# Kernel tuning notes

Measured on AMD Instinct MI355X. Metric: run time of the kernel, lower is better.

Reference implementation:

```python
"""Hybrid decoder block: multi-head latent attention (MLA) and an S5-style diagonal
complex state-space layer run in parallel on the same RMS-normalised input. They are
merged by per-channel sigmoid gates computed from that input, followed by one output
projection, then a dense SwiGLU FFN and a final RMSNorm.

Learned meta tokens are prepended to every sequence and dropped from the output.

Inputs:  x (BATCH, SEQ, D_MODEL) float32 plus parameters (see setup_inputs).
Output:  (BATCH, SEQ, D_MODEL).
"""
import math
import jax, jax.numpy as jnp
from jax import lax

D_MODEL = 2048
BATCH = 2
SEQ = 4096
DEPTH = 1

N_META = 16
EPS = 1e-6
MLA_HEADS = 16
Q_LORA = 512
KV_LORA = 512
QK_NOPE = 128
QK_ROPE = 64
V_HEAD = 128
ROPE_THETA = 10000.0
Q_BLOCK = 128
SSM_WIDTH = 1024
SSM_GROUP = 16
SSM_GROUPS = SSM_WIDTH // SSM_GROUP
SSM_STATE = 64
DT_MIN = 1e-3
DT_MAX = 1e-1
N_BRANCH = 2
D_FF = -(-8 * D_MODEL // (3 * 256)) * 256
OFF_Q = Q_LORA
OFF_KV = OFF_Q + KV_LORA
OFF_KR = OFF_KV + QK_ROPE
OFF_U = OFF_KR + SSM_WIDTH
IN_WIDTH = OFF_U + N_BRANCH * D_MODEL


def rms_norm(x, g):
    xf = x.astype(jnp.float32)
    y = xf * lax.rsqrt(jnp.mean(xf * xf, axis=-1, keepdims=True) + EPS)
    return y.astype(x.dtype) * g.astype(x.dtype)


def rope_tables(length):
    half = QK_ROPE // 2
    freqs = ROPE_THETA ** (-jnp.arange(half, dtype=jnp.float32) / half)
    ang = jnp.arange(length, dtype=jnp.float32)[:, None] * freqs[None, :]
    return jnp.cos(ang), jnp.sin(ang)


def apply_rope(x, cos, sin):
    half = QK_ROPE // 2
    x1, x2 = x[..., :half], x[..., half:]
    c, s = cos.astype(x.dtype), sin.astype(x.dtype)
    return jnp.concatenate([x1 * c - x2 * s, x2 * c + x1 * s], axis=-1)


def mla_attention(q_nope, q_rope, k_nope, k_rope, v):
    length = q_nope.shape[1]
    scale = (QK_NOPE + QK_ROPE) ** -0.5
    outs = []
    for start in range(0, length, Q_BLOCK):
        end = min(start + Q_BLOCK, length)
        s = (jnp.einsum('bqhd,bkhd->bhqk', q_nope[:, start:end], k_nope[:, :end])
             + jnp.einsum('bqhr,bkr->bhqk', q_rope[:, start:end], k_rope[:, :end]))
        s = s.astype(jnp.float32) * scale
        q_pos = jnp.arange(start, end)[:, None]
        k_pos = jnp.arange(end)[None, :]
        s = jnp.where(k_pos <= q_pos, s, -jnp.inf)
        p = jax.nn.softmax(s, axis=-1).astype(v.dtype)
        outs.append(jnp.einsum('bhqk,bkhd->bqhd', p, v[:, :end]))
    return jnp.concatenate(outs, axis=1)


def s5_scan(u, lam_re, lam_im, log_step, b_re, b_im, c_re, c_im, d):
    f32 = jnp.float32
    step = jnp.exp(log_step.astype(f32))[:, None]
    lr, li = lam_re.astype(f32), lam_im.astype(f32)
    mag = jnp.exp(lr * step)
    ab_re, ab_im = mag * jnp.cos(li * step), mag * jnp.sin(li * step)
    den = lr * lr + li * li
    nr, ni = ab_re - 1.0, ab_im
    coef_re = (nr * lr + ni * li) / den
    coef_im = (ni * lr - nr * li) / den
    br, bi = b_re.astype(f32), b_im.astype(f32)
    bb_re = coef_re[..., None] * br - coef_im[..., None] * bi
    bb_im = coef_re[..., None] * bi + coef_im[..., None] * br
    uf = u.astype(f32)
    bu_re = jnp.einsum('blgp,gnp->blgn', uf, bb_re)
    bu_im = jnp.einsum('blgp,gnp->blgn', uf, bb_im)
    a_re = jnp.broadcast_to(ab_re, bu_re.shape)
    a_im = jnp.broadcast_to(ab_im, bu_im.shape)

    def combine(e1, e2):
        a1r, a1i, b1r, b1i = e1
        a2r, a2i, b2r, b2i = e2
        return (a2r * a1r - a2i * a1i,
                a2r * a1i + a2i * a1r,
                a2r * b1r - a2i * b1i + b2r,
                a2r * b1i + a2i * b1r + b2i)

    _, _, x_re, x_im = lax.associative_scan(combine, (a_re, a_im, bu_re, bu_im), axis=1)
    y = (jnp.einsum('blgn,gpn->blgp', x_re, c_re.astype(f32))
         - jnp.einsum('blgn,gpn->blgp', x_im, c_im.astype(f32))
         + d.astype(f32) * uf)
    return y


def setup_inputs(seed: int = 0) -> dict:
    key = jax.random.key(seed)
    ks = jax.random.split(key, 32)
    f32 = jnp.float32
    nrm = lambda k, shape, scale: jax.random.normal(k, shape, f32) * scale
    gain = lambda k, shape: 1.0 + 0.02 * jax.random.normal(k, shape, f32)
    G, N, P = SSM_GROUPS, SSM_STATE, SSM_GROUP
    lam_re = -0.5 * jnp.exp(0.05 * jax.random.normal(ks[9], (DEPTH, G, N), f32))
    lam_im = jnp.broadcast_to(math.pi * jnp.arange(N, dtype=f32), (DEPTH, G, N))
    log_step = jax.random.uniform(ks[10], (DEPTH, G), f32, math.log(DT_MIN), math.log(DT_MAX))
    return {
        "x": nrm(ks[0], (BATCH, SEQ, D_MODEL), 1.0),
        "meta_tokens": nrm(ks[1], (N_META, D_MODEL), 1.0),
        "norm_mix": gain(ks[2], (DEPTH, D_MODEL)),
        "w_in": nrm(ks[3], (DEPTH, D_MODEL, IN_WIDTH), D_MODEL ** -0.5),
        "norm_q": gain(ks[4], (DEPTH, Q_LORA)),
        "w_q_up": nrm(ks[5], (DEPTH, Q_LORA, MLA_HEADS * (QK_NOPE + QK_ROPE)), Q_LORA ** -0.5),
        "norm_kv": gain(ks[6], (DEPTH, KV_LORA)),
        "w_kv_up": nrm(ks[7], (DEPTH, KV_LORA, MLA_HEADS * (QK_NOPE + V_HEAD)), KV_LORA ** -0.5),
        "w_attn_proj": nrm(ks[8], (DEPTH, MLA_HEADS * V_HEAD, D_MODEL), (MLA_HEADS * V_HEAD) ** -0.5),
        "ssm_lambda_re": lam_re,
        "ssm_lambda_im": lam_im,
        "ssm_log_step": log_step,
        "ssm_b_re": nrm(ks[11], (DEPTH, G, N, P), (2 * P) ** -0.5),
        "ssm_b_im": nrm(ks[12], (DEPTH, G, N, P), (2 * P) ** -0.5),
        "ssm_c_re": nrm(ks[13], (DEPTH, G, P, N), N ** -0.5),
        "ssm_c_im": nrm(ks[14], (DEPTH, G, P, N), N ** -0.5),
        "ssm_d": nrm(ks[15], (DEPTH, G, P), 1.0),
        "w_glu_val": nrm(ks[16], (DEPTH, SSM_WIDTH, D_MODEL), SSM_WIDTH ** -0.5),
        "w_glu_gate": nrm(ks[17], (DEPTH, SSM_WIDTH, D_MODEL), SSM_WIDTH ** -0.5),
        "w_out": nrm(ks[18], (DEPTH, D_MODEL, D_MODEL), D_MODEL ** -0.5),
        "norm_ffn": gain(ks[19], (DEPTH, D_MODEL)),
        "w_ffn_gate": nrm(ks[20], (DEPTH, D_MODEL, D_FF), D_MODEL ** -0.5),
        "w_ffn_up": nrm(ks[21], (DEPTH, D_MODEL, D_FF), D_MODEL ** -0.5),
        "w_ffn_down": nrm(ks[22], (DEPTH, D_FF, D_MODEL), D_FF ** -0.5),
        "norm_final": gain(ks[23], (D_MODEL,)),
    }


def reference(x, meta_tokens, norm_mix, w_in, norm_q, w_q_up, norm_kv, w_kv_up, w_attn_proj,
              ssm_lambda_re, ssm_lambda_im, ssm_log_step, ssm_b_re, ssm_b_im, ssm_c_re, ssm_c_im,
              ssm_d, w_glu_val, w_glu_gate, w_out, norm_ffn, w_ffn_gate, w_ffn_up, w_ffn_down,
              norm_final):
    bsz = x.shape[0]
    meta = jnp.broadcast_to(meta_tokens[None].astype(x.dtype), (bsz, N_META, D_MODEL))
    h = jnp.concatenate([meta, x], axis=1)
    length = h.shape[1]
    cos, sin = rope_tables(length)
    for l in range(DEPTH):
        n = rms_norm(h, norm_mix[l])
        z = n @ w_in[l]
        q_lat, kv_lat, k_r, u, gates = jnp.split(z, [OFF_Q, OFF_KV, OFF_KR, OFF_U], axis=-1)
        q = (rms_norm(q_lat, norm_q[l]) @ w_q_up[l]).reshape(bsz, length, MLA_HEADS, QK_NOPE + QK_ROPE)
        kv = (rms_norm(kv_lat, norm_kv[l]) @ w_kv_up[l]).reshape(bsz, length, MLA_HEADS, QK_NOPE + V_HEAD)
        q_nope = q[..., :QK_NOPE]
        q_rope = apply_rope(q[..., QK_NOPE:], cos[:, None, :], sin[:, None, :])
        k_nope, v = kv[..., :QK_NOPE], kv[..., QK_NOPE:]
        k_rope = apply_rope(k_r, cos, sin)
        attn = mla_attention(q_nope, q_rope, k_nope, k_rope, v).reshape(bsz, length, MLA_HEADS * V_HEAD)
        attn_out = attn @ w_attn_proj[l]
        y = s5_scan(u.reshape(bsz, length, SSM_GROUPS, SSM_GROUP),
                    ssm_lambda_re[l], ssm_lambda_im[l], ssm_log_step[l],
                    ssm_b_re[l], ssm_b_im[l], ssm_c_re[l], ssm_c_im[l], ssm_d[l])
        y = jax.nn.gelu(y.reshape(bsz, length, SSM_WIDTH).astype(h.dtype))
        ssm_out = (y @ w_glu_val[l]) * jax.nn.sigmoid(y @ w_glu_gate[l])
        g = gates.reshape(bsz, length, N_BRANCH, D_MODEL)
        mixed = jax.nn.sigmoid(g[:, :, 0]) * attn_out + jax.nn.sigmoid(g[:, :, 1]) * ssm_out
        h = h + mixed @ w_out[l]
        m = rms_norm(h, norm_ffn[l])
        h = h + (jax.nn.silu(m @ w_ffn_gate[l]) * (m @ w_ffn_up[l])) @ w_ffn_down[l]
    out = rms_norm(h, norm_final)
    return out[:, N_META:]
```

## Files before the change

kernel.hip:

```cpp
#include <hip/hip_runtime.h>
#include <cstdio>
#include <cstdint>

#define LAS __attribute__((address_space(3)))
#define GAS __attribute__((address_space(1)))
typedef unsigned short bf16;
typedef short bf16x8 __attribute__((ext_vector_type(8)));
typedef short s16x4 __attribute__((ext_vector_type(4)));
typedef float f32x2 __attribute__((ext_vector_type(2)));
typedef float f32x4 __attribute__((ext_vector_type(4)));
typedef float f32x16 __attribute__((ext_vector_type(16)));
typedef unsigned u32x2 __attribute__((ext_vector_type(2)));
typedef unsigned u32x4 __attribute__((ext_vector_type(4)));

#ifndef MK_SPLIT
#define MK_SPLIT 0
#endif

constexpr int DM = 2048, SEQ = 4096, NBATCH = 2, NMETA = 16, LTOT = SEQ + NMETA, LPAD = 4160;
constexpr int MTOK = NBATCH * SEQ;
constexpr int MROWS = MTOK + 256;
constexpr int NH = 16, DQK = 192, DNOPE = 128, DROPE = 64, DV = 128, QLORA = 512, KVLORA = 512;
constexpr int SSMW = 1024, NG = 64, NS = 64, TC = 16, NCH = SEQ / TC  , KY = 384, KS = 256;
constexpr int DFF = 5632, INW = 6208, NWIN = 6400;
constexpr float EPS = 1e-6f;
constexpr float QSCALE = 0.07216878364870322f * 1.4426950408889634f;
constexpr int NWAVES = 8;
constexpr int N_PHASES = 11;

constexpr size_t MiB = 1u << 20;
constexpr size_t WS_CTL = 0, CTL_ZERO_BYTES = 1 * MiB;
constexpr int CW_TMO = 0, CW_BAR = 4096;
constexpr size_t OFF_SSQ_Q = 64 * 1024, OFF_SSQ_KV = 128 * 1024, OFF_SSQ_H1 = 192 * 1024, OFF_SSQ_H2 = 256 * 1024;
constexpr size_t WS_RS1 = 1 * MiB;
constexpr size_t WS_CS = 1 * MiB + 64 * 1024;
constexpr size_t WS_APOW = 2 * MiB + 256 * 1024;
constexpr size_t WS_BBAR = 3 * MiB;
constexpr size_t WS_X0 = 3 * MiB + 512 * 1024;
constexpr size_t WS_UMETA = 3 * MiB + 576 * 1024;
constexpr size_t WS_WIN = 4 * MiB;
constexpr size_t WS_SLOC = 4 * MiB;
constexpr size_t WS_P = 4 * MiB;
constexpr size_t WS_H1B = 4 * MiB;
constexpr size_t WS_WQ = 29 * MiB;
constexpr size_t WS_WKV = 32 * MiB;
constexpr size_t WS_BTS = 36 * MiB;
constexpr size_t WS_BTY = 41 * MiB;
constexpr size_t WS_WGLU = 53 * MiB;
constexpr size_t WS_WAP = 61 * MiB;
constexpr size_t WS_F = 36 * MiB;
constexpr size_t WS_XB = 69 * MiB;
constexpr size_t WS_O = 69 * MiB;
constexpr size_t WS_UA = 102 * MiB;
constexpr size_t WS_MIXED = 102 * MiB;
constexpr size_t WS_QLAT = 126 * MiB;
constexpr size_t WS_Y = 126 * MiB;
constexpr size_t WS_KVLAT = 134 * MiB;
constexpr size_t WS_KR = 143 * MiB;
constexpr size_t WS_Q = 145 * MiB;
constexpr size_t WS_KN = 193 * MiB;
constexpr size_t WS_V = 226 * MiB;
constexpr size_t WS_WOUT = 170 * MiB;
constexpr size_t WS_WFFN = 178 * MiB;
constexpr size_t WS_WDOWN = 222 * MiB;
constexpr size_t WS_END = 259 * MiB;
static_assert(WS_WDOWN + (size_t)2048 * 5632 * 2 <= 244 * MiB && WS_V + (size_t)2 * 16 * 4160 * 128 * 2 <= WS_END, "ws map");
static_assert(WS_F + (size_t)8192 * 5632 * 2 <= WS_QLAT && WS_UA + (size_t)NG * 512 * KY * 2 <= WS_QLAT, "ws map 2");
// ... 91 lines not shown
    PG8_WAIT_V(6); PG8_BAR;
    for (;;) {
        const bool has_next = S.next(ui + 1, nxt);
        const char* nA = has_next ? nxt.A : cA; const char* nB = has_next ? nxt.B : cB; const unsigned nlda = has_next ? nxt.lda : lda, nldb = has_next ? nxt.ldb : ldb;
        const int nt = cur.nt;
        for (int t = 0; t < nt; t += 2) {
            const bool last = (t == nt - 2);
            const char* a1 = cA + (size_t)(t + 1) * kstep;
            const char* a2 = last ? nA : cA + (size_t)(t + 2) * kstep; const char* b2 = last ? nB : cB + (size_t)(t + 2) * kstep;
            const unsigned la2 = last ? nlda : lda, lb2 = last ? nldb : ldb;
            const char* a3 = a2 + kstep; const char* b3 = b2 + kstep;
            PG8_LDB(B0, 0, 0); PG8_LDB(B1, 0, 1); PG8_SCHED; PG8_LDA(At, 0, 0); PG8_STAGE(PG8_SA(1, 1), a1 + (size_t)HALF * lda, RA, lda);
            PG8_WAIT_V(8); PG8_WAIT_L(0); PG8_BAR; PG8_MMA(0, 0, At, B0); PG8_MMA(0, 1, At, B1); PG8_BAR; PG8_SCHED;
            PG8_LDA(At, 0, 1); PG8_STAGE(PG8_SB(0, 0), b2, RB, lb2); PG8_STAGE(PG8_SB(0, 1), b2 + (size_t)HALF * lb2, RB, lb2); PG8_STAGE(PG8_SA(0, 0), a2, RA, la2);
            PG8_WAIT_V(8); PG8_WAIT_L(0); PG8_BAR; PG8_MMA(1, 0, At, B0); PG8_MMA(1, 1, At, B1); PG8_BAR; PG8_SCHED;
            PG8_LDB(B0, 1, 0); PG8_LDB(B1, 1, 1); PG8_SCHED; PG8_LDA(At, 1, 0); PG8_STAGE(PG8_SA(0, 1), a2 + (size_t)HALF * la2, RA, la2);
            PG8_WAIT_V(8); PG8_WAIT_L(0); PG8_BAR; PG8_MMA(0, 0, At, B0); PG8_MMA(0, 1, At, B1); PG8_BAR; PG8_SCHED;
            PG8_LDA(At, 1, 1); PG8_STAGE(PG8_SB(1, 0), b3, RB, lb2); PG8_STAGE(PG8_SB(1, 1), b3 + (size_t)HALF * lb2, RB, lb2); PG8_STAGE(PG8_SA(1, 0), a3, RA, la2);
            PG8_WAIT_V(8); PG8_WAIT_L(0); PG8_BAR; PG8_MMA(1, 0, At, B0); PG8_MMA(1, 1, At, B1); PG8_BAR; PG8_SCHED;
        }
        if (wr == 0) PG8_BAR;
        E(acc, cur, wr, wc, fr, fq);
        if (!has_next) break;
#pragma unroll
        for (int a = 0; a < 2; ++a)
#pragma unroll
            for (int b = 0; b < 2; ++b)
#pragma unroll
                for (int m = 0; m < 4; ++m)
#pragma unroll
                    for (int n = 0; n < 2; ++n) acc[a][b][m][n] = (f32x4){0.f, 0.f, 0.f, 0.f};
        cur = nxt; cA = nA; cB = nB; lda = nlda; ldb = nldb; ++ui;
        if (wr == 1) PG8_BAR;
    }
    PG8_WAIT_V(0);
    PG8_BAR;
#undef PG8_SA
#undef PG8_SB
#undef PG8_STAGE
#undef PG8_LDA
#undef PG8_LDB
#undef PG8_MMA
#undef PG8_WAIT_V
#undef PG8_WAIT_L
#undef PG8_BAR
#undef PG8_SCHED
}
}
using pg8::Unit;

enum { K_QLAT = 0, K_KVLAT, K_U, K_GATES, K_KR, K_QN, K_QR, K_KV, K_SLOC, K_Y, K_GLU, K_AP, K_OUT, K_FFN, K_DOWN };

template <int PH> struct Epi {
    const Ptrs& P;
    __device__ __forceinline__ explicit Epi(const Ptrs& p) : P(p) {}
    __device__ __forceinline__ void operator()(f32x4 (&acc)[2][2][4][2], const Unit& u, int wr, int wc, int fr, int fq) const {
        const int kind = u.kind;
#pragma unroll
        for (int ai = 0; ai < 2; ++ai)
#pragma unroll
            for (int m = 0; m < 4; ++m) {
                const int rt = ai * 128 + wr * 64 + m * 16 + fr;
                const int row = u.pm * 256 + rt;
                const int c8 = wc * 32 + fq * 8;
                if constexpr (PH == 1) {
                    const float rs = P.rs1_()[row];
                    if (kind == K_QLAT || kind == K_KVLAT) {
                        bf16* dst = (kind == K_QLAT ? P.qlat_() : P.kvlat_()) + (size_t)row * 512 + (u.pn & 1) * 256 + c8;
                        float ss = 0.f;
#pragma unroll
                        for (int bj = 0; bj < 2; ++bj) { const f32x4 v0 = acc[ai][bj][m][0] * rs, v1 = acc[ai][bj][m][1] * rs;
                            ss += (v0[0] * v0[0] + v0[1] * v0[1]) + (v0[2] * v0[2] + v0[3] * v0[3]) + (v1[0] * v1[0] + v1[1] * v1[1]) + (v1[2] * v1[2] + v1[3] * v1[3]);
                            *(u32x4*)(dst + bj * 128) = pack8(v0, v1); }
                        ss += __shfl_xor(ss, 16); ss += __shfl_xor(ss, 32);
                        if (fq == 0) atomicAdd((kind == K_QLAT ? P.ssq_q_() : P.ssq_kv_()) + row, ss);
                    } else if (kind == K_U) {
#pragma unroll
                        for (int bj = 0; bj < 2; ++bj) { const f32x4 v0 = acc[ai][bj][m][0] * rs, v1 = acc[ai][bj][m][1] * rs;
                            const int chan = (u.pn - 4) * 256 + bj * 128 + c8;
                            if (u.pm < 32) { const int b = row >> 12, i = row & 4095, c = i >> 4, s = i & 15, g = chan >> 4, p0 = chan & 15;
                                *(u32x4*)(P.ua_() + ((size_t)(g * 512 + b * 256 + c) * KY + s * 16 + p0)) = pack8(v0, v1); }
                            else if (rt < NMETA) { *(f32x4*)(P.umeta_() + rt * 1024 + chan) = v0; *(f32x4*)(P.umeta_() + rt * 1024 + chan + 4) = v1; } }
                    } else if (kind == K_GATES) {
#pragma unroll
                        for (int bj = 0; bj < 2; ++bj) { f32x4 v0 = acc[ai][bj][m][0] * rs, v1 = acc[ai][bj][m][1] * rs;
#pragma unroll
                            for (int j = 0; j < 4; ++j) { v0[j] = fast_sigmoid(v0[j]); v1[j] = fast_sigmoid(v1[j]); }
                            *(u32x4*)(P.sg_() + (size_t)row * 4096 + (u.pn - 8) * 256 + bj * 128 + c8) = pack8(v0, v1); }
                    } else {
                        if (wc < 2) { const int jp = wc * 4 + fq; const bool real = u.pm < 32; const int pos = real ? NMETA + (row & 4095) : rt;
                            if (real || rt < NMETA) {
                                const f32x4 x1 = acc[ai][0][m][0] * rs, x2 = acc[ai][0][m][1] * rs;
                                const f32x4 cs0 = *(const f32x4*)(P.cs_() + (size_t)pos * 32 + jp * 4), cs1 = *(const f32x4*)(P.cs_() + (size_t)pos * 32 + jp * 4 + 2);
                                const f32x4 cc = {cs0[0], cs0[2], cs1[0], cs1[2]}, sn = {cs0[1], cs0[3], cs1[1], cs1[3]};
                                const f32x4 o1 = x1 * cc - x2 * sn, o2 = x2 * cc + x1 * sn;
                                u32x2 w1, w2; w1.x = cvt_pk_bf16(o1[0], o1[1]); w1.y = cvt_pk_bf16(o1[2], o1[3]); w2.x = cvt_pk_bf16(o2[0], o2[1]); w2.y = cvt_pk_bf16(o2[2], o2[3]);
                                if (real) { bf16* d = P.kr_() + ((size_t)(row >> 12) * LPAD + pos) * 64 + jp * 4; *(u32x2*)d = w1; *(u32x2*)(d + 32) = w2; }
                                else { bf16* d = P.kr_() + (size_t)pos * 64 + jp * 4; *(u32x2*)d = w1; *(u32x2*)(d + 32) = w2; d += (size_t)LPAD * 64; *(u32x2*)d = w1; *(u32x2*)(d + 32) = w2; } } }
                    }
                } else if constexpr (PH == 2) {
                    if (kind == K_QN) {
                        const float sc = rsqrtf(P.ssq_q_()[row] * (1.0f / 512.0f) + EPS) * QSCALE; const int b = row >> 12, i = row & 4095;
#pragma unroll
                        for (int bj = 0; bj < 2; ++bj) { const int h = u.pn * 2 + bj;
                            *(u32x4*)(P.q_() + ((size_t)(b * NH + h) * SEQ + i) * DQK + c8) = pack8(acc[ai][bj][m][0] * sc, acc[ai][bj][m][1] * sc); }
                    } else if (kind == K_QR) {
                        const float sc = rsqrtf(P.ssq_q_()[row] * (1.0f / 512.0f) + EPS) * QSCALE; const int b = row >> 12, i = row & 4095, pos = NMETA + i;
                        const int jp = (wc & 1) * 4 + fq;
                        const f32x4 cs0 = *(const f32x4*)(P.cs_() + (size_t)pos * 32 + jp * 4), cs1 = *(const f32x4*)(P.cs_() + (size_t)pos * 32 + jp * 4 + 2);
                        const f32x4 cc = {cs0[0], cs0[2], cs1[0], cs1[2]}, sn = {cs0[1], cs0[3], cs1[1], cs1[3]};
// ... 245 lines not shown
        __builtin_amdgcn_s_sleep(1);
        if ((++sp & 255u) == 0u) { if (xb_ld(&bar[XB_TMO])) break; if (sp > XB_SPIN_CAP) { atomicAdd(&bar[XB_TMO], 1u); break; } }
    }
    nloc = mine > 0u ? mine : 1u; nx = cnt > 0u ? cnt : 1u;
}
__device__ __forceinline__ void xcd_barrier(const XcdBarrier& b) {
    asm volatile("s_waitcnt vmcnt(0)" ::: "memory");
    __syncthreads();
    if (threadIdx.x == 0) {
        unsigned* bar = b.bar;
        __builtin_amdgcn_s_waitcnt(0);
        unsigned nloc = b.st[0], nx = b.st[1];
        if (nloc == 0u) { xcd_barrier_complete(bar, b.x, nloc, nx); b.st[0] = nloc; b.st[1] = nx; }
        const unsigned old = xb_add(&bar[XB_XSUB(b.x)], 1u);
        const unsigned gen = old / nloc;
        if (old + 1u == (gen + 1u) * nloc) {
            __builtin_amdgcn_fence(__ATOMIC_RELEASE, "agent");
            asm volatile("s_waitcnt vmcnt(0)" ::: "memory");
            const unsigned og = xb_add(&bar[XB_TOP], 1u);
            const unsigned tg = og / nx;
            if (og + 1u == (tg + 1u) * nx) xb_add(&bar[XB_TOPGEN], 1u);
            else XB_SPIN(xb_ld(&bar[XB_TOPGEN]) == tg, bar);
            __builtin_amdgcn_fence(__ATOMIC_ACQUIRE, "agent");
            xb_add(&bar[XB_XGEN(b.x)], 1u);
            asm volatile("s_waitcnt vmcnt(0)" ::: "memory");
        } else {
            XB_SPIN(xb_ld(&bar[XB_XGEN(b.x)]) == gen, bar);
            __builtin_amdgcn_fence(__ATOMIC_ACQUIRE, "agent");
            asm volatile("s_waitcnt vmcnt(0)" ::: "memory");
        }
    }
    __syncthreads();
}

enum { J_WIN = 0, J_WQ, J_WKV, J_WGLU, J_WAP, J_WOUT, J_WFFN, J_WDOWN };
struct ConvSrc { const float* p; };
template <int JOB> __device__ __forceinline__ const float* conv_src(const Ptrs& P, int r) {
    if constexpr (JOB == J_WIN) {
        if (r < 1024) return P.w_in_() + r;
        if (r < 2048) return P.w_in_() + 1088 + (r - 1024);
        if (r < 6144) return P.w_in_() + 2112 + (r - 2048);
        if (r < 6208) { const int rr = r - 6144, jp = rr >> 3, n = (rr >> 2) & 1, j = rr & 3; return P.w_in_() + 1024 + n * 32 + jp * 4 + j; }
        return nullptr;
    } else if constexpr (JOB == J_WQ) {
        if (r < 2048) return P.w_q_up_() + (r >> 7) * 192 + (r & 127);
        const int rr = r - 2048, h = rr >> 6, w = rr & 63, jp = w >> 3, n = (w >> 2) & 1, j = w & 3; return P.w_q_up_() + h * 192 + 128 + n * 32 + jp * 4 + j;
    } else if constexpr (JOB == J_WKV) { return P.w_kv_up_() + r;
    } else if constexpr (JOB == J_WGLU) { const int t = r >> 8, bj = (r >> 7) & 1, c = r & 127; return (bj ? P.w_glu_gate_() : P.w_glu_val_()) + t * 128 + c;
    } else if constexpr (JOB == J_WAP) { return P.w_attn_proj_() + r;
    } else if constexpr (JOB == J_WOUT) { return P.w_out_() + r;
    } else if constexpr (JOB == J_WFFN) { const int t = r >> 8, bj = (r >> 7) & 1, c = r & 127; return (bj ? P.w_ffn_up_() : P.w_ffn_gate_()) + t * 128 + c;
    } else { return P.w_ffn_down_() + r; }
}
template <int JOB> __device__ __forceinline__ void conv_item(const Ptrs& P, int item, LAS float* scr, int lane) {
    constexpr int K = (JOB == J_WIN || JOB == J_WAP || JOB == J_WOUT || JOB == J_WFFN) ? 2048 : (JOB == J_WQ || JOB == J_WKV) ? 512 : (JOB == J_WGLU) ? 1024 : 5632;
    constexpr int NOUT = (JOB == J_WIN) ? NWIN : (JOB == J_WQ) ? 3072 : (JOB == J_WKV || JOB == J_WGLU) ? 4096 : (JOB == J_WFFN) ? 11264 : 2048;
    constexpr int LDS_ = (JOB == J_WIN) ? INW : (JOB == J_WQ) ? 3072 : (JOB == J_WKV) ? 4096 : (JOB == J_WGLU || JOB == J_WAP || JOB == J_WOUT || JOB == J_WDOWN) ? 2048 : 5632;
    const float* gain = (JOB == J_WIN) ? P.norm_mix_() : (JOB == J_WQ) ? P.norm_q_() : (JOB == J_WKV) ? P.norm_kv_() : (JOB == J_WFFN) ? P.norm_ffn_() : nullptr;
    bf16* WT = (JOB == J_WIN) ? P.win_() : (JOB == J_WQ) ? P.wq_() : (JOB == J_WKV) ? P.wkv_() : (JOB == J_WGLU) ? P.wglu_() : (JOB == J_WAP) ? P.wap_() : (JOB == J_WOUT) ? P.wout_() : (JOB == J_WFFN) ? P.wffn_() : P.wdown_();
    constexpr int nblk = NOUT / 32; const int kb = item / nblk, nb = item % nblk, k0 = 64 * kb, n0 = 32 * nb;
    const float* src = conv_src<JOB>(P, n0 + (lane & 31));
#pragma unroll 8
    for (int i = 0; i < 32; ++i) { const int kk = 2 * i + (lane >> 5); float v = 0.f;
        if (src) { v = src[(size_t)(k0 + kk) * LDS_]; if (gain) v *= gain[k0 + kk]; }
        scr[kk * 33 + (lane & 31)] = v; }
    LDS_WAIT(); asm volatile("" ::: "memory");
    const int c = lane & 7;
#pragma unroll
    for (int j = 0; j < 4; ++j) { const int n = (lane >> 3) + 8 * j; const LAS float* s = scr + (8 * c) * 33 + n;
        u32x4 o; o.x = cvt_pk_bf16(s[0 * 33], s[1 * 33]); o.y = cvt_pk_bf16(s[2 * 33], s[3 * 33]); o.z = cvt_pk_bf16(s[4 * 33], s[5 * 33]); o.w = cvt_pk_bf16(s[6 * 33], s[7 * 33]);
        *(u32x4*)(WT + (size_t)(n0 + n) * K + k0 + 8 * c) = o; }
    LDS_WAIT(); asm volatile("" ::: "memory");
}
constexpr int conv_items(int K, int NOUT) { return (K / 64) * (NOUT / 32); }
__device__ __forceinline__ float wave_sum(float v) {
#pragma unroll
    for (int o = 1; o < 64; o <<= 1) v += __shfl_xor(v, o);
    return v;
}
__device__ __forceinline__ void ssm_build(const Ptrs& P, int g, LAS unsigned char* lds) {
    LAS f32x2* apw = (LAS f32x2*)lds;
    LAS f32x2* bb = (LAS f32x2*)(lds + 17 * 64 * 8);
    LAS f32x2* cc = bb + 64 * 16;
    LAS float* ktab = (LAS float*)(cc + 16 * 64);
    const int tid = threadIdx.x;
    const float step = expf(P.log_step_()[g]);
    if (tid < 64) { const int n = tid; const float lr = P.lam_re_()[g * 64 + n], li = P.lam_im_()[g * 64 + n];
        const float th = li * step, lm = lr * step;
        for (int k = 0; k <= 16; ++k) { const float mag = expf((float)k * lm); float sn, cs; sincosf((float)k * th, &sn, &cs); const f32x2 a = {mag * cs, mag * sn}; apw[k * 64 + n] = a; P.apow_()[((size_t)g * 17 + k) * 64 + n] = a; }
        const float mag1 = expf(lm); float s1, c1; sincosf(th, &s1, &c1); const float abr = mag1 * c1, abi = mag1 * s1;
        const float den = lr * lr + li * li, nr = abr - 1.0f, ni = abi; const float cr = (nr * lr + ni * li) / den, ci = (ni * lr - nr * li) / den;
        for (int q = 0; q < 16; ++q) { const float br = P.b_re_()[((size_t)g * 64 + n) * 16 + q], bi = P.b_im_()[((size_t)g * 64 + n) * 16 + q];
            const f32x2 w = {cr * br - ci * bi, cr * bi + ci * br}; bb[n * 16 + q] = w; P.bbar_()[((size_t)g * 64 + n) * 16 + q] = w; } }
    for (int e = tid; e < 1024; e += 512) { const int p = e >> 6, n = e & 63; cc[e] = (f32x2){P.c_re_()[((size_t)g * 16 + p) * 64 + n], P.c_im_()[((size_t)g * 16 + p) * 64 + n]}; }
    __syncthreads();
    for (int e = tid; e < 4096; e += 512) { const int k = e >> 8, p = (e >> 4) & 15, q = e & 15; float acc = 0.f;
        for (int n = 0; n < 64; ++n) { const f32x2 a = apw[k * 64 + n], b = bb[n * 16 + q], c = cc[p * 64 + n];
            const float wr_ = a.x * b.x - a.y * b.y, wi_ = a.x * b.y + a.y * b.x; acc += c.x * wr_ - c.y * wi_; }
        if (k == 0 && p == q) acc += P.ssm_d_()[g * 16 + p];
        ktab[e] = acc; }
    __syncthreads();
    bf16* bty = P.bty_() + (size_t)g * 256 * KY;
    for (int e = tid; e < 256 * KY / 2; e += 512) { const int row = (2 * e) / KY, col = (2 * e) % KY; const int t = row >> 4, p = row & 15; float v[2];
#pragma unroll
        for (int z = 0; z < 2; ++z) { const int cl = col + z;
            if (cl < 256) { const int s = cl >> 4, q = cl & 15; v[z] = (s <= t) ? ktab[((t - s) * 16 + p) * 16 + q] : 0.f; }
            else { const int n = (cl - 256) & 63; const f32x2 a = apw[(t + 1) * 64 + n], c = cc[p * 64 + n]; v[z] = (cl < 320) ? (c.x * a.x - c.y * a.y) : -(c.x * a.y + c.y * a.x); } }
        *(unsigned*)(bty + (size_t)row * KY + col) = cvt_pk_bf16(v[0], v[1]); }
    bf16* bts = P.bts_() + (size_t)g * 128 * KS;
    for (int e = tid; e < 128 * KS / 2; e += 512) { const int row = (2 * e) / KS, col = (2 * e) % KS; const int n = row & 63; float v[2];
#pragma unroll
        for (int z = 0; z < 2; ++z) { const int cl = col + z, s = cl >> 4, q = cl & 15; const f32x2 a = apw[(15 - s) * 64 + n], b = bb[n * 16 + q];
            v[z] = (row < 64) ? (a.x * b.x - a.y * b.y) : (a.x * b.y + a.y * b.x); }
        *(unsigned*)(bts + (size_t)row * KS + col) = cvt_pk_bf16(v[0], v[1]); }
    __syncthreads();
}

__global__ void __launch_bounds__(NWAVES * 64, 2) hybrid_fwd(Args args) {
    extern __shared__ __attribute__((aligned(16))) unsigned char lds_raw[];
    LAS unsigned char* lds = (LAS unsigned char*)lds_raw;
    volatile LAS unsigned* MISC = (volatile LAS unsigned*)(lds + MISC_OFF);
    const int tid = threadIdx.x, lane = tid & 63, wave = __builtin_amdgcn_readfirstlane(tid >> 6);
    const int G = gridDim.x; const int bx = blockIdx.x; const int vcu = (G % 8 == 0) ? (bx % 8) * (G / 8) + bx / 8 : bx;
    const Ptrs P(args);
    for (int u = tid; u < (LDS_BYTES - LDSCTL_OFF) / 4; u += NWAVES * 64) ((LAS unsigned*)(lds + LDSCTL_OFF))[u] = 0u;
    __syncthreads();
    XcdBarrier bar; bar.bar = P.ctl_() + CW_BAR; bar.x = 0; bar.st = nullptr;
    if (!MK_SPLIT) bar = xcd_barrier_post(P.ctl_() + CW_BAR, MISC + 8);
    const int lo = args.ph_lo, hi = args.ph_hi;
#define IN(k) (lo <= (k) && (k) < hi)
#define SEAM(k) do { if (IN(k) && IN((k) + 1)) xcd_barrier(bar); } while (0)
    const int gw = vcu * NWAVES + wave, NGW = G * NWAVES;
    const int gt = vcu * (NWAVES * 64) + tid, NGT = G * NWAVES * 64;

    if (IN(0)) {
        if (vcu < NG) ssm_build(P, vcu, lds);
        LAS float* scr = (LAS float*)(lds + wave * 16384);
        {
            constexpr int I0 = conv_items(2048, NWIN), I1 = conv_items(512, 3072), I2 = conv_items(512, 4096), I3 = conv_items(1024, 4096), I4 = conv_items(2048, 2048);
            for (int it = gw; it < I0 + I1 + I2 + I3 + I4; it += NGW) { int r = it;
                if (r < I0) { conv_item<J_WIN>(P, r, scr, lane); continue; } r -= I0;
                if (r < I1) { conv_item<J_WQ>(P, r, scr, lane); continue; } r -= I1;
                if (r < I2) { conv_item<J_WKV>(P, r, scr, lane); continue; } r -= I2;
                if (r < I3) { conv_item<J_WGLU>(P, r, scr, lane); continue; } r -= I3;
                conv_item<J_WAP>(P, r, scr, lane); }
        }
        for (int m = gw; m < MROWS; m += NGW) {
            GAS u32x2* o8 = (GAS u32x2*)(P.xb_() + (size_t)m * DM) + lane;
            if (m < MTOK + NMETA) { const float* xr = (m < MTOK) ? P.x_() + (size_t)m * DM : P.meta_() + (size_t)(m - MTOK) * DM;
                f32x4 v[8]; float s = 0.f;
#pragma unroll
                for (int j = 0; j < 8; ++j) { v[j] = *((const GAS f32x4*)xr + lane + 64 * j); s += (v[j][0] * v[j][0] + v[j][1] * v[j][1]) + (v[j][2] * v[j][2] + v[j][3] * v[j][3]); }
                s = wave_sum(s); if (lane == 0) P.rs1_()[m] = rsqrtf(s * (1.0f / DM) + EPS);
#pragma unroll
                for (int j = 0; j < 8; ++j) { u32x2 w; w.x = cvt_pk_bf16(v[j][0], v[j][1]); w.y = cvt_pk_bf16(v[j][2], v[j][3]); o8[64 * j] = w; } }
            else { if (lane == 0) P.rs1_()[m] = 1.0f;
#pragma unroll
                for (int j = 0; j < 8; ++j) o8[64 * j] = (u32x2){0u, 0u}; }
        }
        for (int e = gt; e < LTOT * 32; e += NGT) { const int pos = e >> 5, i = e & 31; const float fr_ = (float)pow(10000.0, -(double)i / 32.0); const float ang = (float)pos * fr_;
            P.cs_()[e] = (f32x2){(float)cos((double)ang), (float)sin((double)ang)}; }
        for (int e = gt; e < NBATCH * NH * (LPAD - LTOT) * 16; e += NGT) { const int bh = e / ((LPAD - LTOT) * 16), r = e % ((LPAD - LTOT) * 16); const size_t off = ((size_t)bh * LPAD + LTOT) * 128 + (size_t)r * 8;
            *(u32x4*)(P.kn_() + off) = (u32x4){0u, 0u, 0u, 0u}; *(u32x4*)(P.v_() + off) = (u32x4){0u, 0u, 0u, 0u}; }
        for (int e = gt; e < NBATCH * (LPAD - LTOT) * 8; e += NGT) { const int b = e / ((LPAD - LTOT) * 8), r = e % ((LPAD - LTOT) * 8); *(u32x4*)(P.kr_() + ((size_t)b * LPAD + LTOT) * 64 + (size_t)r * 8) = (u32x4){0u, 0u, 0u, 0u}; }
        for (int e = gt; e < 128 * KS / 8; e += NGT) *(u32x4*)(P.bts_() + (size_t)NG * 128 * KS + (size_t)e * 8) = (u32x4){0u, 0u, 0u, 0u};
    }
    SEAM(0);
    if (IN(1)) { Sched<1> S(P, G, bx); Epi<1> E(P); pg8::gemm_run(lds, S, E); }
    SEAM(1);
    if (IN(2)) {
        if (vcu < 8) { const int e = vcu * 512 + tid, g = e >> 6, n = e & 63; float xr = 0.f, xi = 0.f;
            for (int s = 0; s < NMETA; ++s) { const f32x2 a = P.apow_()[((size_t)g * 17 + (15 - s)) * 64 + n]; float br = 0.f, bi = 0.f;
                for (int q = 0; q < 16; ++q) { const f32x2 w = P.bbar_()[((size_t)g * 64 + n) * 16 + q]; const float uu = P.umeta_()[s * 1024 + g * 16 + q]; br += w.x * uu; bi += w.y * uu; }
                xr += a.x * br - a.y * bi; xi += a.x * bi + a.y * br; }
            P.x0_()[e] = (f32x2){xr, xi}; }
        Sched<2> S(P, G, bx); Epi<2> E(P); pg8::gemm_run(lds, S, E);
    }
    SEAM(2);
    if (IN(3)) {
        {
            const int w = vcu; const int b = w >> 7, g = (w >> 1) & 63, n = (w & 1) * 32 + (tid & 31), seg = tid >> 5;
            if (w < 256) {
                const f32x2 A16 = P.apow_()[((size_t)g * 17 + 16) * 64 + n];
                f32x2 A256 = A16;
#pragma unroll
                for (int z = 0; z < 4; ++z) A256 = (f32x2){A256.x * A256.x - A256.y * A256.y, 2.f * A256.x * A256.y};
                const float* sl = P.sloc_() + ((size_t)(g * 512 + b * 256 + seg * 16)) * 128 + n;
                float sre[16], sim[16];
#pragma unroll
                for (int j = 0; j < 16; ++j) { sre[j] = sl[j * 128]; sim[j] = sl[j * 128 + 64]; }
                float tr = 0.f, ti = 0.f;
#pragma unroll
                for (int j = 0; j < 16; ++j) { const float nr = A16.x * tr - A16.y * ti + sre[j], ni = A16.x * ti + A16.y * tr + sim[j]; tr = nr; ti = ni; }
                LAS f32x2* T = (LAS f32x2*)lds;
                T[seg * 32 + (tid & 31)] = (f32x2){tr, ti};
                __syncthreads();
                const f32x2 x0v = P.x0_()[g * 64 + n]; float xr = x0v.x, xi = x0v.y;
                for (int s2 = 0; s2 < seg; ++s2) { const f32x2 tv = T[s2 * 32 + (tid & 31)]; const float nr = A256.x * xr - A256.y * xi + tv.x, ni = A256.x * xi + A256.y * xr + tv.y; xr = nr; xi = ni; }
                bf16* ua = P.ua_() + ((size_t)(g * 512 + b * 256 + seg * 16)) * KY + 256 + n;
#pragma unroll
                for (int j = 0; j < 16; ++j) { ua[(size_t)j * KY] = (bf16)(cvt_pk_bf16(xr, 0.f) & 0xffffu); ua[(size_t)j * KY + 64] = (bf16)(cvt_pk_bf16(xi, 0.f) & 0xffffu);
                    const float nr = A16.x * xr - A16.y * xi + sre[j], ni = A16.x * xi + A16.y * xr + sim[j]; xr = nr; xi = ni; }
            }
            __syncthreads();
        }
        for (int it = vcu; it < 256; it += G) { const int bh = it >> 3, xq = it & 7;
            for (int pass = 0; pass < 2; ++pass) att::attn_block(P, bh >> 4, bh & 15, pass ? 15 - xq : xq, (LAS char*)lds); }
    }
    SEAM(3);
    if (IN(4)) {
        LAS float* scr = (LAS float*)(lds + wave * 16384);
        constexpr int I0 = conv_items(2048, 2048), I1 = conv_items(2048, 11264), I2 = conv_items(5632, 2048);
        for (int it = gw; it < I0 + I1 + I2; it += NGW) { int r = it;
            if (r < I0) { conv_item<J_WOUT>(P, r, scr, lane); continue; } r -= I0;
            if (r < I1) { conv_item<J_WFFN>(P, r, scr, lane); continue; } r -= I1;
            conv_item<J_WDOWN>(P, r, scr, lane); }
        __syncthreads();
        Sched<4> S(P, G, bx); Epi<4> E(P); pg8::gemm_run(lds, S, E);
    }
    SEAM(4);
    if (IN(5)) { Sched<5> S(P, G, bx); Epi<5> E(P); pg8::gemm_run(lds, S, E); }
    SEAM(5);
    if (IN(6)) { Sched<6> S(P, G, bx); Epi<6> E(P); pg8::gemm_run(lds, S, E); }
    SEAM(6);
    if (IN(7)) { Sched<7> S(P, G, bx); Epi<7> E(P); pg8::gemm_run(lds, S, E); }
    SEAM(7);
    if (IN(8)) { Sched<8> S(P, G, bx); Epi<8> E(P); pg8::gemm_run(lds, S, E); }
    SEAM(8);
    if (IN(9)) { Sched<9> S(P, G, bx); Epi<9> E(P); pg8::gemm_run(lds, S, E); }
    SEAM(9);
    if (IN(10)) {
        const bool bad = __hip_atomic_load(P.ctl_() + CW_BAR + XB_TMO, RLX_AGENT) != 0u;
        unsigned lane_ = threadIdx.x; asm volatile("" : "+v"(lane_)); lane_ &= 63u;
        for (int m = gw; m < MTOK; m += NGW) { const float rs = bad ? __builtin_nanf("") : rsqrtf(P.ssq_h2_()[m] * (1.0f / DM) + EPS);
            GAS f32x4* o = (GAS f32x4*)(P.out_() + (size_t)m * DM) + lane_;
#pragma unroll
            for (int j = 0; j < 8; ++j) { const f32x4 g = *((const GAS f32x4*)P.norm_final_() + lane_ + 64 * j); o[64 * j] = o[64 * j] * rs * g; } }
    }
#undef IN
#undef SEAM
}

extern "C" void kernel_launch(void* const* d_in, const int* in_sizes, int n_in, void* d_out, int out_size, void* d_ws, size_t ws_size, hipStream_t stream) {
    static int grid = 0;
    if (grid == 0) {
        if (n_in != 25 || in_sizes[0] != MTOK * DM || out_size != MTOK * DM || ws_size < WS_END) {
            fprintf(stderr, "kernel_launch: unexpected shapes (n_in %d, in0 %d, out %d, ws %zu < %zu)\n", n_in, n_in > 0 ? in_sizes[0] : -1, out_size, ws_size, (size_t)WS_END); grid = -1; return; }
        int dev = 0, cus = 0, per_cu = 0;
        if (hipGetDevice(&dev) != hipSuccess || hipDeviceGetAttribute(&cus, hipDeviceAttributeMultiprocessorCount, dev) != hipSuccess) { grid = -1; return; }
        if (hipFuncSetAttribute((const void*)hybrid_fwd, hipFuncAttributeMaxDynamicSharedMemorySize, LDS_BYTES) != hipSuccess) { fprintf(stderr, "kernel_launch: hipFuncSetAttribute failed\n"); grid = -1; return; }
        if (hipOccupancyMaxActiveBlocksPerMultiprocessor(&per_cu, (const void*)hybrid_fwd, NWAVES * 64, LDS_BYTES) != hipSuccess || per_cu < 1) {
            fprintf(stderr, "kernel_launch: occupancy query reports %d workgroups per CU\n", per_cu); (void)hipGetLastError(); grid = -1; return; }
        grid = cus;
    }
    if (grid < 0) return;
    if (hipMemsetAsync((char*)d_ws + WS_CTL, 0, CTL_ZERO_BYTES, stream) != hipSuccess) { fprintf(stderr, "kernel_launch: memset failed\n"); return; }
    Args a{};
    for (int i = 0; i < 25; ++i) a.in[i] = (const float*)d_in[i];
    a.out = (float*)d_out; a.ws = (unsigned char*)d_ws;
#if MK_SPLIT
    for (int ph = 0; ph < N_PHASES; ++ph) { a.ph_lo = ph; a.ph_hi = ph + 1; hipLaunchKernelGGL(hybrid_fwd, dim3(grid), dim3(NWAVES * 64), LDS_BYTES, stream, a); }
#else
    a.ph_lo = 0; a.ph_hi = N_PHASES;
    hipLaunchKernelGGL(hybrid_fwd, dim3(grid), dim3(NWAVES * 64), LDS_BYTES, stream, a);
#endif
    const hipError_t le = hipPeekAtLastError();
    if (le != hipSuccess) fprintf(stderr, "kernel_launch: launch failed: %s\n", hipGetErrorName(le));
}
```

Baseline: 1.570 ms.

## Vectorize weight conversion, split SSM table build across four CUs, add probe hooks

The weight transpose/convert-to-bf16 routine now reads float4 vectors straight into registers and writes 16-element bf16 rows, with no LDS scratch staging, so each item covers 64 output columns. The SSM table build is split across four workgroups per group, each writing a quarter of the bty/bts tables, which spreads that serial prologue work. The phase-4 conversion loop gets a static uneven assignment that gives some blocks 2 items and others 3. Compile-time probe macros for repeating phases or dry-run epilogues are also added, but they are off by default.

Result: faster. 1.361 ms (-13.3%).

```diff
diff --git a/kernel.hip b/kernel.hip
--- a/kernel.hip
+++ b/kernel.hip
@@ -13,6 +13,16 @@
 typedef unsigned u32x2 __attribute__((ext_vector_type(2)));
 typedef unsigned u32x4 __attribute__((ext_vector_type(4)));
 
+#ifndef PROBE_ATT
+#define PROBE_ATT 1
+#endif
+#ifndef PROBE_PH
+#define PROBE_PH -1
+#endif
+#ifndef PROBE_N
+#define PROBE_N 0
+#endif
+#define PROBE_CNT(k) ((PROBE_PH == (k)) ? PROBE_N : 0)
 #ifndef MK_SPLIT
 #define MK_SPLIT 0
 #endif
@@ -210,10 +220,20 @@
 enum { K_QLAT = 0, K_KVLAT, K_U, K_GATES, K_KR, K_QN, K_QR, K_KV, K_SLOC, K_Y, K_GLU, K_AP, K_OUT, K_FFN, K_DOWN };
 
 template <int PH> struct Epi {
-    const Ptrs& P;
-    __device__ __forceinline__ explicit Epi(const Ptrs& p) : P(p) {}
+    const Ptrs& P; bool dry;
+    __device__ __forceinline__ explicit Epi(const Ptrs& p, bool d = false) : P(p), dry(d) {}
     __device__ __forceinline__ void operator()(f32x4 (&acc)[2][2][4][2], const Unit& u, int wr, int wc, int fr, int fq) const {
         const int kind = u.kind;
+        if (dry) {
+#pragma unroll
+            for (int a = 0; a < 2; ++a)
+#pragma unroll
+                for (int b = 0; b < 2; ++b)
+#pragma unroll
+                    for (int m = 0; m < 4; ++m)
+#pragma unroll
+                        for (int n = 0; n < 2; ++n) asm volatile("" :: "v"(acc[a][b][m][n]));
+            return; }
 #pragma unroll
         for (int ai = 0; ai < 2; ++ai)
 #pragma unroll
@@ -565,33 +585,37 @@
     } else if constexpr (JOB == J_WFFN) { const int t = r >> 8, bj = (r >> 7) & 1, c = r & 127; return (bj ? P.w_ffn_up_() : P.w_ffn_gate_()) + t * 128 + c;
     } else { return P.w_ffn_down_() + r; }
 }
-template <int JOB> __device__ __forceinline__ void conv_item(const Ptrs& P, int item, LAS float* scr, int lane) {
+template <int JOB> __device__ __forceinline__ void conv_item(const Ptrs& P, int item, int lane) {
     constexpr int K = (JOB == J_WIN || JOB == J_WAP || JOB == J_WOUT || JOB == J_WFFN) ? 2048 : (JOB == J_WQ || JOB == J_WKV) ? 512 : (JOB == J_WGLU) ? 1024 : 5632;
     constexpr int NOUT = (JOB == J_WIN) ? NWIN : (JOB == J_WQ) ? 3072 : (JOB == J_WKV || JOB == J_WGLU) ? 4096 : (JOB == J_WFFN) ? 11264 : 2048;
     constexpr int LDS_ = (JOB == J_WIN) ? INW : (JOB == J_WQ) ? 3072 : (JOB == J_WKV) ? 4096 : (JOB == J_WGLU || JOB == J_WAP || JOB == J_WOUT || JOB == J_WDOWN) ? 2048 : 5632;
     const float* gain = (JOB == J_WIN) ? P.norm_mix_() : (JOB == J_WQ) ? P.norm_q_() : (JOB == J_WKV) ? P.norm_kv_() : (JOB == J_WFFN) ? P.norm_ffn_() : nullptr;
     bf16* WT = (JOB == J_WIN) ? P.win_() : (JOB == J_WQ) ? P.wq_() : (JOB == J_WKV) ? P.wkv_() : (JOB == J_WGLU) ? P.wglu_() : (JOB == J_WAP) ? P.wap_() : (JOB == J_WOUT) ? P.wout_() : (JOB == J_WFFN) ? P.wffn_() : P.wdown_();
-    constexpr int nblk = NOUT / 32; const int kb = item / nblk, nb = item % nblk, k0 = 64 * kb, n0 = 32 * nb;
-    const float* src = conv_src<JOB>(P, n0 + (lane & 31));
-#pragma unroll 8
-    for (int i = 0; i < 32; ++i) { const int kk = 2 * i + (lane >> 5); float v = 0.f;
-        if (src) { v = src[(size_t)(k0 + kk) * LDS_]; if (gain) v *= gain[k0 + kk]; }
-        scr[kk * 33 + (lane & 31)] = v; }
-    LDS_WAIT(); asm volatile("" ::: "memory");
-    const int c = lane & 7;
-#pragma unroll
-    for (int j = 0; j < 4; ++j) { const int n = (lane >> 3) + 8 * j; const LAS float* s = scr + (8 * c) * 33 + n;
-        u32x4 o; o.x = cvt_pk_bf16(s[0 * 33], s[1 * 33]); o.y = cvt_pk_bf16(s[2 * 33], s[3 * 33]); o.z = cvt_pk_bf16(s[4 * 33], s[5 * 33]); o.w = cvt_pk_bf16(s[6 * 33], s[7 * 33]);
-        *(u32x4*)(WT + (size_t)(n0 + n) * K + k0 + 8 * c) = o; }
-    LDS_WAIT(); asm volatile("" ::: "memory");
-}
-constexpr int conv_items(int K, int NOUT) { return (K / 64) * (NOUT / 32); }
+    constexpr int nblk = NOUT / 64; const int kb = item / nblk, nb = item % nblk, n0 = 64 * nb + 4 * (lane & 15), kk = 64 * kb + 16 * (lane >> 4);
+    const float* src = conv_src<JOB>(P, n0);
+    f32x4 v[16];
+    if (src) { src += (size_t)kk * LDS_;
+#pragma unroll
+        for (int i = 0; i < 16; ++i) v[i] = *(const f32x4*)(src + (size_t)i * LDS_);
+        if (gain) {
+#pragma unroll
+            for (int i = 0; i < 4; ++i) { const f32x4 g = *(const f32x4*)(gain + kk + 4 * i); v[4 * i] *= g[0]; v[4 * i + 1] *= g[1]; v[4 * i + 2] *= g[2]; v[4 * i + 3] *= g[3]; } } }
+    else {
+#pragma unroll
+        for (int i = 0; i < 16; ++i) v[i] = (f32x4){0.f, 0.f, 0.f, 0.f}; }
+#pragma unroll
+    for (int j = 0; j < 4; ++j) { u32x4 o0, o1;
+        o0.x = cvt_pk_bf16(v[0][j], v[1][j]); o0.y = cvt_pk_bf16(v[2][j], v[3][j]); o0.z = cvt_pk_bf16(v[4][j], v[5][j]); o0.w = cvt_pk_bf16(v[6][j], v[7][j]);
+        o1.x = cvt_pk_bf16(v[8][j], v[9][j]); o1.y = cvt_pk_bf16(v[10][j], v[11][j]); o1.z = cvt_pk_bf16(v[12][j], v[13][j]); o1.w = cvt_pk_bf16(v[14][j], v[15][j]);
+        bf16* d = WT + (size_t)(n0 + j) * K + kk; *(u32x4*)d = o0; *(u32x4*)(d + 8) = o1; }
+}
+constexpr int conv_items(int K, int NOUT) { return (K / 64) * (NOUT / 64); }
 __device__ __forceinline__ float wave_sum(float v) {
 #pragma unroll
     for (int o = 1; o < 64; o <<= 1) v += __shfl_xor(v, o);
     return v;
 }
-__device__ __forceinline__ void ssm_build(const Ptrs& P, int g, LAS unsigned char* lds) {
+__device__ __forceinline__ void ssm_build(const Ptrs& P, int g, int part, LAS unsigned char* lds) {
     LAS f32x2* apw = (LAS f32x2*)lds;
     LAS f32x2* bb = (LAS f32x2*)(lds + 17 * 64 * 8);
     LAS f32x2* cc = bb + 64 * 16;
@@ -600,11 +624,11 @@
     const float step = expf(P.log_step_()[g]);
     if (tid < 64) { const int n = tid; const float lr = P.lam_re_()[g * 64 + n], li = P.lam_im_()[g * 64 + n];
         const float th = li * step, lm = lr * step;
-        for (int k = 0; k <= 16; ++k) { const float mag = expf((float)k * lm); float sn, cs; sincosf((float)k * th, &sn, &cs); const f32x2 a = {mag * cs, mag * sn}; apw[k * 64 + n] = a; P.apow_()[((size_t)g * 17 + k) * 64 + n] = a; }
+        for (int k = 0; k <= 16; ++k) { const float mag = expf((float)k * lm); float sn, cs; sincosf((float)k * th, &sn, &cs); const f32x2 a = {mag * cs, mag * sn}; apw[k * 64 + n] = a; if (part == 0) P.apow_()[((size_t)g * 17 + k) * 64 + n] = a; }
         const float mag1 = expf(lm); float s1, c1; sincosf(th, &s1, &c1); const float abr = mag1 * c1, abi = mag1 * s1;
         const float den = lr * lr + li * li, nr = abr - 1.0f, ni = abi; const float cr = (nr * lr + ni * li) / den, ci = (ni * lr - nr * li) / den;
         for (int q = 0; q < 16; ++q) { const float br = P.b_re_()[((size_t)g * 64 + n) * 16 + q], bi = P.b_im_()[((size_t)g * 64 + n) * 16 + q];
-            const f32x2 w = {cr * br - ci * bi, cr * bi + ci * br}; bb[n * 16 + q] = w; P.bbar_()[((size_t)g * 64 + n) * 16 + q] = w; } }
+            const f32x2 w = {cr * br - ci * bi, cr * bi + ci * br}; bb[n * 16 + q] = w; if (part == 0) P.bbar_()[((size_t)g * 64 + n) * 16 + q] = w; } }
     for (int e = tid; e < 1024; e += 512) { const int p = e >> 6, n = e & 63; cc[e] = (f32x2){P.c_re_()[((size_t)g * 16 + p) * 64 + n], P.c_im_()[((size_t)g * 16 + p) * 64 + n]}; }
     __syncthreads();
     for (int e = tid; e < 4096; e += 512) { const int k = e >> 8, p = (e >> 4) & 15, q = e & 15; float acc = 0.f;
@@ -614,14 +638,14 @@
         ktab[e] = acc; }
     __syncthreads();
     bf16* bty = P.bty_() + (size_t)g * 256 * KY;
-    for (int e = tid; e < 256 * KY / 2; e += 512) { const int row = (2 * e) / KY, col = (2 * e) % KY; const int t = row >> 4, p = row & 15; float v[2];
+    for (int e = tid; e < 64 * KY / 2; e += 512) { const int row = part * 64 + (2 * e) / KY, col = (2 * e) % KY; const int t = row >> 4, p = row & 15; float v[2];
 #pragma unroll
         for (int z = 0; z < 2; ++z) { const int cl = col + z;
             if (cl < 256) { const int s = cl >> 4, q = cl & 15; v[z] = (s <= t) ? ktab[((t - s) * 16 + p) * 16 + q] : 0.f; }
             else { const int n = (cl - 256) & 63; const f32x2 a = apw[(t + 1) * 64 + n], c = cc[p * 64 + n]; v[z] = (cl < 320) ? (c.x * a.x - c.y * a.y) : -(c.x * a.y + c.y * a.x); } }
         *(unsigned*)(bty + (size_t)row * KY + col) = cvt_pk_bf16(v[0], v[1]); }
     bf16* bts = P.bts_() + (size_t)g * 128 * KS;
-    for (int e = tid; e < 128 * KS / 2; e += 512) { const int row = (2 * e) / KS, col = (2 * e) % KS; const int n = row & 63; float v[2];
+    for (int e = tid; e < 32 * KS / 2; e += 512) { const int row = part * 32 + (2 * e) / KS, col = (2 * e) % KS; const int n = row & 63; float v[2];
 #pragma unroll
         for (int z = 0; z < 2; ++z) { const int cl = col + z, s = cl >> 4, q = cl & 15; const f32x2 a = apw[(15 - s) * 64 + n], b = bb[n * 16 + q];
             v[z] = (row < 64) ? (a.x * b.x - a.y * b.y) : (a.x * b.y + a.y * b.x); }
@@ -646,17 +670,17 @@
     const int gw = vcu * NWAVES + wave, NGW = G * NWAVES;
     const int gt = vcu * (NWAVES * 64) + tid, NGT = G * NWAVES * 64;
 
-    if (IN(0)) {
-        if (vcu < NG) ssm_build(P, vcu, lds);
-        LAS float* scr = (LAS float*)(lds + wave * 16384);
+    if (IN(0)) for (int rep0_ = 0; rep0_ < 1 + PROBE_CNT(0); ++rep0_) {
+        __syncthreads();
+        if (vcu < 4 * NG) ssm_build(P, vcu >> 2, vcu & 3, lds);
         {
             constexpr int I0 = conv_items(2048, NWIN), I1 = conv_items(512, 3072), I2 = conv_items(512, 4096), I3 = conv_items(1024, 4096), I4 = conv_items(2048, 2048);
             for (int it = gw; it < I0 + I1 + I2 + I3 + I4; it += NGW) { int r = it;
-                if (r < I0) { conv_item<J_WIN>(P, r, scr, lane); continue; } r -= I0;
-                if (r < I1) { conv_item<J_WQ>(P, r, scr, lane); continue; } r -= I1;
-                if (r < I2) { conv_item<J_WKV>(P, r, scr, lane); continue; } r -= I2;
-                if (r < I3) { conv_item<J_WGLU>(P, r, scr, lane); continue; } r -= I3;
-                conv_item<J_WAP>(P, r, scr, lane); }
+                if (r < I0) { conv_item<J_WIN>(P, r, lane); continue; } r -= I0;
+                if (r < I1) { conv_item<J_WQ>(P, r, lane); continue; } r -= I1;
+                if (r < I2) { conv_item<J_WKV>(P, r, lane); continue; } r -= I2;
+                if (r < I3) { conv_item<J_WGLU>(P, r, lane); continue; } r -= I3;
+                conv_item<J_WAP>(P, r, lane); }
         }
         for (int m = gw; m < MROWS; m += NGW) {
             GAS u32x2* o8 = (GAS u32x2*)(P.xb_() + (size_t)m * DM) + lane;
@@ -679,9 +703,11 @@
         for (int e = gt; e < 128 * KS / 8; e += NGT) *(u32x4*)(P.bts_() + (size_t)NG * 128 * KS + (size_t)e * 8) = (u32x4){0u, 0u, 0u, 0u};
     }
     SEAM(0);
-    if (IN(1)) { Sched<1> S(P, G, bx); Epi<1> E(P); pg8::gemm_run(lds, S, E); }
+    if (IN(1)) { Sched<1> S(P, G, bx); Epi<1> E(P); pg8::gemm_run(lds, S, E);
+        for (int rep_ = 0; rep_ < PROBE_CNT(1); ++rep_) { __syncthreads(); Epi<1> E2(P, true); pg8::gemm_run(lds, S, E2); } }
     SEAM(1);
-    if (IN(2)) {
+    if (IN(2)) for (int rep2_ = 0; rep2_ < 1 + PROBE_CNT(2); ++rep2_) {
+        __syncthreads();
         if (vcu < 8) { const int e = vcu * 512 + tid, g = e >> 6, n = e & 63; float xr = 0.f, xi = 0.f;
             for (int s = 0; s < NMETA; ++s) { const f32x2 a = P.apow_()[((size_t)g * 17 + (15 - s)) * 64 + n]; float br = 0.f, bi = 0.f;
                 for (int q = 0; q < 16; ++q) { const f32x2 w = P.bbar_()[((size_t)g * 64 + n) * 16 + q]; const float uu = P.umeta_()[s * 1024 + g * 16 + q]; br += w.x * uu; bi += w.y * uu; }
@@ -717,30 +743,41 @@
             }
             __syncthreads();
         }
+        for (int rep_ = 0; rep_ < PROBE_ATT; ++rep_)
         for (int it = vcu; it < 256; it += G) { const int bh = it >> 3, xq = it & 7;
             for (int pass = 0; pass < 2; ++pass) att::attn_block(P, bh >> 4, bh & 15, pass ? 15 - xq : xq, (LAS char*)lds); }
     }
     SEAM(3);
-    if (IN(4)) {
-        LAS float* scr = (LAS float*)(lds + wave * 16384);
+    if (IN(4)) for (int rep4_ = 0; rep4_ < 1 + PROBE_CNT(4); ++rep4_) {
+        __syncthreads();
         constexpr int I0 = conv_items(2048, 2048), I1 = conv_items(2048, 11264), I2 = conv_items(5632, 2048);
-        for (int it = gw; it < I0 + I1 + I2; it += NGW) { int r = it;
-            if (r < I0) { conv_item<J_WOUT>(P, r, scr, lane); continue; } r -= I0;
-            if (r < I1) { conv_item<J_WFFN>(P, r, scr, lane); continue; } r -= I1;
-            conv_item<J_WDOWN>(P, r, scr, lane); }
+        {
+            const bool heavy = bx < 128; const int nsl = heavy ? 2 : 3; const int s0 = heavy ? (bx * NWAVES + wave) * 2 : 128 * NWAVES * 2 + ((bx - 128) * NWAVES + wave) * 3;
+            const int NSL = 128 * NWAVES * 2 + (G - 128) * NWAVES * 3;
+            for (int base = 0; base < I0 + I1 + I2; base += NSL)
+                for (int k = 0; k < nsl; ++k) { int r = base + s0 + k; if (r >= I0 + I1 + I2) break;
+                    if (r < I0) { conv_item<J_WOUT>(P, r, lane); continue; } r -= I0;
+                    if (r < I1) { conv_item<J_WFFN>(P, r, lane); continue; } r -= I1;
+                    conv_item<J_WDOWN>(P, r, lane); }
+        }
         __syncthreads();
         Sched<4> S(P, G, bx); Epi<4> E(P); pg8::gemm_run(lds, S, E);
     }
     SEAM(4);
-    if (IN(5)) { Sched<5> S(P, G, bx); Epi<5> E(P); pg8::gemm_run(lds, S, E); }
+    if (IN(5)) { Sched<5> S(P, G, bx); Epi<5> E(P); pg8::gemm_run(lds, S, E);
+        for (int rep_ = 0; rep_ < PROBE_CNT(5); ++rep_) { __syncthreads(); Epi<5> E2(P, false); pg8::gemm_run(lds, S, E2); } }
     SEAM(5);
-    if (IN(6)) { Sched<6> S(P, G, bx); Epi<6> E(P); pg8::gemm_run(lds, S, E); }
+    if (IN(6)) { Sched<6> S(P, G, bx); Epi<6> E(P); pg8::gemm_run(lds, S, E);
+        for (int rep_ = 0; rep_ < PROBE_CNT(6); ++rep_) { __syncthreads(); Epi<6> E2(P, false); pg8::gemm_run(lds, S, E2); } }
     SEAM(6);
-    if (IN(7)) { Sched<7> S(P, G, bx); Epi<7> E(P); pg8::gemm_run(lds, S, E); }
+    if (IN(7)) { Sched<7> S(P, G, bx); Epi<7> E(P); pg8::gemm_run(lds, S, E);
+        for (int rep_ = 0; rep_ < PROBE_CNT(7); ++rep_) { __syncthreads(); Epi<7> E2(P, true); pg8::gemm_run(lds, S, E2); } }
     SEAM(7);
-    if (IN(8)) { Sched<8> S(P, G, bx); Epi<8> E(P); pg8::gemm_run(lds, S, E); }
+    if (IN(8)) { Sched<8> S(P, G, bx); Epi<8> E(P); pg8::gemm_run(lds, S, E);
+        for (int rep_ = 0; rep_ < PROBE_CNT(8); ++rep_) { __syncthreads(); Epi<8> E2(P, false); pg8::gemm_run(lds, S, E2); } }
     SEAM(8);
-    if (IN(9)) { Sched<9> S(P, G, bx); Epi<9> E(P); pg8::gemm_run(lds, S, E); }
+    if (IN(9)) { Sched<9> S(P, G, bx); Epi<9> E(P); pg8::gemm_run(lds, S, E);
+        for (int rep_ = 0; rep_ < PROBE_CNT(9); ++rep_) { __syncthreads(); Epi<9> E2(P, true); pg8::gemm_run(lds, S, E2); } }
     SEAM(9);
     if (IN(10)) {
         const bool bad = __hip_atomic_load(P.ctl_() + CW_BAR + XB_TMO, RLX_AGENT) != 0u;
```
